# Optimization experiments

Hardware: AMD Instinct MI355X
Metric: run time of the kernel (lower is better)

The kernel has to match this reference:

```python
import math
import jax
import jax.numpy as jnp
from jax import lax
import numpy as np

D_MODEL = 1024
BATCH = 16
SEQ = 2048
DEPTH = 4
DEC_BATCH = 8
DEC_SEQ = 4096

HEAD_DIM = 64
ROPE_THETA = 10000.0
Q_BLOCK = 128
LN_EPS = 1e-5
RMS_EPS = 1e-6
NEG_INF = -1e30

A_HEADS = 4
A_HALF = HEAD_DIM // 2
A_W = A_HEADS * HEAD_DIM

B_HEADS = 6
B_Q_RANK = 256
B_KV_RANK = 128
B_NOPE = 64
B_ROPE = 32
B_V = 64
B_W = B_HEADS * B_V

C_GROUPS = ((128, 1), (512, 4), (2048, 16))
C_HPG = 2
C_HEADS = C_HPG * len(C_GROUPS)
C_W = C_HEADS * HEAD_DIM

COL_A = 3 * A_W
COL_B = B_Q_RANK + B_KV_RANK + B_ROPE
COL_C = 3 * C_W
IN_COLS = COL_A + COL_B + COL_C
MIX_W = A_W + B_W + C_W

N_GROUPS = 4
EXPERTS_PER_GROUP = 8
N_EXPERTS = N_GROUPS * EXPERTS_PER_GROUP
TOP_K_INNER = 2
D_EXPERT = 512
MOE_BLOCK = 128

DN_ALPHA = (2 * DEPTH) ** 0.25
DN_BETA = (8 * DEPTH) ** -0.25


def rope_tables(seq, dim):
    inv_freq = 1.0 / (ROPE_THETA ** (jnp.arange(0, dim, 2, dtype=jnp.float32) / dim))
    ang = jnp.arange(seq, dtype=jnp.float32)[:, None] * inv_freq[None, :]
    return jnp.cos(ang), jnp.sin(ang)


def apply_rope(x, cos, sin):
    shape = (1, x.shape[1]) + (1,) * (x.ndim - 3) + (cos.shape[-1],)
    c = cos.reshape(shape).astype(x.dtype)
    s = sin.reshape(shape).astype(x.dtype)
    x1, x2 = jnp.split(x, 2, axis=-1)
    return jnp.concatenate([x1 * c - x2 * s, x1 * s + x2 * c], axis=-1)


def layer_norm(x, g, b):
    xf = x.astype(jnp.float32)
    mu = jnp.mean(xf, axis=-1, keepdims=True)
    var = jnp.mean(jnp.square(xf - mu), axis=-1, keepdims=True)
    return ((xf - mu) * lax.rsqrt(var + LN_EPS) * g.astype(jnp.float32) + b.astype(jnp.float32)).astype(x.dtype)


def rms_norm(x, g):
    xf = x.astype(jnp.float32)
    ms = jnp.mean(jnp.square(xf), axis=-1, keepdims=True)
    return (xf * lax.rsqrt(ms + RMS_EPS) * g.astype(jnp.float32)).astype(x.dtype)


def to_query_blocks(t):
    b, s = t.shape[:2]
    return jnp.moveaxis(t.reshape((b, s // Q_BLOCK, Q_BLOCK) + t.shape[2:]), 1, 0)


def from_query_blocks(o):
    o = jnp.moveaxis(o, 0, 1)
    return o.reshape((o.shape[0], o.shape[1] * o.shape[2]) + o.shape[3:])


def differential_attention(q, k, v, lam):
    q = q * (A_HALF ** -0.5)

    def block(qb):
        s = jnp.einsum('bqhcd,bkhcd->bchqk', qb, k, preferred_element_type=jnp.float32)
        p = jax.nn.softmax(s, axis=-1)
        w = (p[:, 0] - lam * p[:, 1]).astype(v.dtype)
        return jnp.einsum('bhqk,bkhd->bqhd', w, v)

    return from_query_blocks(lax.map(block, to_query_blocks(q)))


def latent_attention(q_nope, q_rope, k_nope, k_rope, v):
    scale = (B_NOPE + B_ROPE) ** -0.5

    def block(args):
        qn, qr = args
        s = (jnp.einsum('bqhd,bkhd->bhqk', qn, k_nope, preferred_element_type=jnp.float32)
             + jnp.einsum('bqhr,bkr->bhqk', qr, k_rope, preferred_element_type=jnp.float32)) * scale
        p = jax.nn.softmax(s, axis=-1).astype(v.dtype)
        return jnp.einsum('bhqk,bkhd->bqhd', p, v)

    return from_query_blocks(lax.map(block, (to_query_blocks(q_nope), to_query_blocks(q_rope))))


def dilated_window_attention(q, k, v, r, side):
    b, s_len, h, d = q.shape
    L = s_len // r
    nb = -(-L // side)
    lp = nb * side

    def to_sub(t):
        return jnp.swapaxes(t.reshape(b, L, r, h, d), 1, 2).reshape(b * r, L, h, d)

    def from_sub(t):
        rest = t.shape[2:]
        return jnp.swapaxes(t.reshape((b, r, L) + rest), 1, 2).reshape((b, s_len) + rest)

    qs = to_sub(q * (d ** -0.5))
    qs = jnp.pad(qs, ((0, 0), (0, lp - L), (0, 0), (0, 0))).reshape(b * r, nb, side, h, d)
    pad_kv = ((0, 0), (side, lp - L + side), (0, 0), (0, 0))

    def windows(t):
        tb = jnp.pad(to_sub(t), pad_kv).reshape(b * r, nb + 2, side, h, d)
        return jnp.concatenate([tb[:, :-2], tb[:, 1:-1], tb[:, 2:]], axis=2)

    kw, vw = windows(k), windows(v)
    s = jnp.einsum('bnqhd,bnkhd->bnhqk', qs, kw, preferred_element_type=jnp.float32)
    qi = jnp.arange(side)[:, None]
    kt = jnp.arange(3 * side)[None, :]
    rel = kt - side - qi
    kidx = jnp.arange(nb)[:, None, None] * side + kt[None] - side
    valid = (jnp.abs(rel) <= side)[None] & (kidx >= 0) & (kidx < L)
    s = jnp.where(valid[None, :, None], s, NEG_INF)
    lse = jax.nn.logsumexp(s, axis=-1)
    p = jnp.exp(s - lse[..., None]).astype(v.dtype)
    o = jnp.einsum('bnhqk,bnkhd->bnqhd', p, vw).reshape(b * r, lp, h, d)[:, :L]
    lse = jnp.swapaxes(lse, 2, 3).reshape(b * r, lp, h)[:, :L]
    return from_sub(o), from_sub(lse)


def dilated_mixture_attention(q, k, v):
    outs, lses = [], []
    for g, (window, dil) in enumerate(C_GROUPS):
        hs = slice(g * C_HPG, (g + 1) * C_HPG)
        o, l = dilated_window_attention(q[:, :, hs], k[:, :, hs], v[:, :, hs], dil, window // (2 * dil))
        outs.append(o)
        lses.append(l)
    alpha = jax.nn.softmax(jnp.stack(lses), axis=0)
    return jnp.concatenate([o * a[..., None].astype(o.dtype) for o, a in zip(outs, alpha)], axis=2)


def expert_dispatch(xf, eid, ew, w1, w3, w2):
    n, d = xf.shape
    a = n * TOP_K_INNER
    e_flat = eid.reshape(a).astype(jnp.int32)
    order = jnp.argsort(e_flat)
    e_sorted = e_flat[order]
    counts = jnp.bincount(e_flat, length=N_EXPERTS).astype(jnp.int32)
    padded = (counts + MOE_BLOCK - 1) // MOE_BLOCK * MOE_BLOCK
    pad_end = jnp.cumsum(padded)
    pad_start = pad_end - padded
    start = jnp.cumsum(counts) - counts
    dest = pad_start[e_sorted] + jnp.arange(a, dtype=jnp.int32) - start[e_sorted]
    n_blocks = -(-(a + N_EXPERTS * (MOE_BLOCK - 1)) // MOE_BLOCK)
    p_len = n_blocks * MOE_BLOCK
    slot_tok = jnp.full((p_len,), n, jnp.int32).at[dest].set((order // TOP_K_INNER).astype(jnp.int32))
    slot_w = jnp.zeros((p_len,), xf.dtype).at[dest].set(ew.reshape(a)[order].astype(xf.dtype))
    blk_start = jnp.arange(n_blocks, dtype=jnp.int32) * MOE_BLOCK
    blk_exp = jnp.minimum(jnp.searchsorted(pad_end, blk_start, side='right'), N_EXPERTS - 1)
    x_pad = jnp.concatenate([xf, jnp.zeros((1, d), xf.dtype)], axis=0)

    def run(args):
        tok, e = args
        xb = x_pad[tok]
        hid = jax.nn.silu(xb @ w1[e]) * (xb @ w3[e])
        return hid @ w2[e]

    yb = lax.map(run, (slot_tok.reshape(n_blocks, MOE_BLOCK), blk_exp)).reshape(p_len, d)
    y = jnp.zeros((n + 1, d), xf.dtype).at[slot_tok].add(yb * slot_w[:, None])
    return y[:n]


def hierarchical_moe(x, w_coarse, w_fine, w1, w3, w2):
    b, s, d = x.shape
    xf = x.reshape(b * s, d)
    cl = jnp.einsum('nd,dg->ng', xf, w_coarse).astype(jnp.float32)
    cp = jax.nn.softmax(cl, axis=-1)
    grp = jnp.argmax(cl, axis=-1)
    pg = jnp.take_along_axis(cp, grp[:, None], axis=1)[:, 0]
    fl = jnp.einsum('nd,gde->nge', xf, w_fine).astype(jnp.float32)
    fl = jnp.take_along_axis(fl, grp[:, None, None], axis=1)[:, 0]
    tv, ti = lax.top_k(fl, TOP_K_INNER)
    tw = jax.nn.softmax(tv, axis=-1) * pg[:, None]
    eid = grp[:, None] * EXPERTS_PER_GROUP + ti
    return expert_dispatch(xf, eid, tw, w1, w3, w2).reshape(b, s, d)


def encoder_layer(x, layer_idx, rope_a, rope_b, rope_c, w_in, lam_vecs, subln_g, q_norm_g, w_uq,
                  kv_norm_g, w_ukv, w_out, ln1_g, ln1_b, w_coarse, w_fine, w1, w3, w2, ln2_g, ln2_b):
    b, s, _ = x.shape
    h = x @ w_in
    h_a, h_b, h_c = jnp.split(h, [COL_A, COL_A + COL_B], axis=-1)

    qa, ka, va = jnp.split(h_a, 3, axis=-1)
    qa = apply_rope(qa.reshape(b, s, A_HEADS, 2, A_HALF), *rope_a)
    ka = apply_rope(ka.reshape(b, s, A_HEADS, 2, A_HALF), *rope_a)
    va = va.reshape(b, s, A_HEADS, HEAD_DIM)
    lam_init = 0.8 - 0.6 * math.exp(-0.3 * layer_idx)
    lv = lam_vecs.astype(jnp.float32)
    lam = jnp.exp(jnp.sum(lv[0] * lv[1])) - jnp.exp(jnp.sum(lv[2] * lv[3])) + lam_init
    oa = rms_norm(differential_attention(qa, ka, va, lam), subln_g) * (1.0 - lam_init)

    c_q, c_kv, k_rope = jnp.split(h_b, [B_Q_RANK, B_Q_RANK + B_KV_RANK], axis=-1)
    qb = (rms_norm(c_q, q_norm_g) @ w_uq).reshape(b, s, B_HEADS, B_NOPE + B_ROPE)
    q_nope, q_rope = jnp.split(qb, [B_NOPE], axis=-1)
    kvb = (rms_norm(c_kv, kv_norm_g) @ w_ukv).reshape(b, s, B_HEADS, B_NOPE + B_V)
    k_nope, vb = jnp.split(kvb, [B_NOPE], axis=-1)
    ob = latent_attention(q_nope, apply_rope(q_rope, *rope_b), k_nope, apply_rope(k_rope, *rope_b), vb)

    qc, kc, vc = [t.reshape(b, s, C_HEADS, HEAD_DIM) for t in jnp.split(h_c, 3, axis=-1)]
    oc = dilated_mixture_attention(apply_rope(qc, *rope_c), apply_rope(kc, *rope_c), vc)

    mix = jnp.concatenate([oa.reshape(b, s, A_W), ob.reshape(b, s, B_W), oc.reshape(b, s, C_W)], axis=-1) @ w_out
    x = layer_norm(DN_ALPHA * x + mix, ln1_g, ln1_b)
    x = layer_norm(DN_ALPHA * x + hierarchical_moe(x, w_coarse, w_fine, w1, w3, w2), ln2_g, ln2_b)
    return x


def setup_inputs(seed: int = 0) -> dict:
    key = jax.random.key(seed)
    ks = jax.random.split(key, 20)
    f32 = jnp.float32

    def nrm(k, shape, scale):
        return jax.random.normal(k, shape, f32) * scale

    in_scale = np.concatenate([
        np.ones(2 * A_W), np.full(A_W, DN_BETA),
        np.ones(COL_B),
        np.ones(2 * C_W), np.full(C_W, DN_BETA)]).astype(np.float32)
    ukv_scale = np.tile(np.concatenate([np.ones(B_NOPE), np.full(B_V, DN_BETA)]), B_HEADS).astype(np.float32)
    return {
        'x_prompt': nrm(ks[0], (BATCH, SEQ, D_MODEL), 1.0),
        'x_sample': nrm(ks[1], (DEC_BATCH, DEC_SEQ, D_MODEL), 1.0),
        'w_in': nrm(ks[2], (DEPTH, D_MODEL, IN_COLS), D_MODEL ** -0.5) * in_scale,
        'diff_lambda': nrm(ks[3], (DEPTH, 4, A_HALF), 0.1),
        'diff_subln': 1.0 + nrm(ks[4], (DEPTH, HEAD_DIM), 0.1),
        'mla_q_norm': 1.0 + nrm(ks[5], (DEPTH, B_Q_RANK), 0.1),
        'mla_w_uq': nrm(ks[6], (DEPTH, B_Q_RANK, B_HEADS * (B_NOPE + B_ROPE)), B_Q_RANK ** -0.5),
        'mla_kv_norm': 1.0 + nrm(ks[7], (DEPTH, B_KV_RANK), 0.1),
        'mla_w_ukv': nrm(ks[8], (DEPTH, B_KV_RANK, B_HEADS * (B_NOPE + B_V)), B_KV_RANK ** -0.5) * ukv_scale,
        'w_out': nrm(ks[9], (DEPTH, MIX_W, D_MODEL), MIX_W ** -0.5 * DN_BETA),
        'ln1_g': 1.0 + nrm(ks[10], (DEPTH, D_MODEL), 0.1),
        'ln1_b': nrm(ks[11], (DEPTH, D_MODEL), 0.02),
        'moe_w_coarse': nrm(ks[12], (DEPTH, D_MODEL, N_GROUPS), D_MODEL ** -0.5),
        'moe_w_fine': nrm(ks[13], (DEPTH, N_GROUPS, D_MODEL, EXPERTS_PER_GROUP), D_MODEL ** -0.5),
        'moe_w1': nrm(ks[14], (DEPTH, N_EXPERTS, D_MODEL, D_EXPERT), D_MODEL ** -0.5),
        'moe_w3': nrm(ks[15], (DEPTH, N_EXPERTS, D_MODEL, D_EXPERT), D_MODEL ** -0.5 * DN_BETA),
# ... rest of the reference not shown
```

## Files before the change

kernel.hip:

```cpp
#include <hip/hip_runtime.h>
#include <cstdio>
#include <cstdint>

#ifndef OPT_ATTN
#define OPT_ATTN 1
#endif
#ifndef OPT_GEMM
#define OPT_GEMM 1
#endif
#ifndef MK_ONE_LAUNCH
#define MK_ONE_LAUNCH 1
#endif

#define GAS __attribute__((address_space(1)))
#define LAS __attribute__((address_space(3)))
typedef unsigned short bf16_t;
typedef short bf16x8 __attribute__((ext_vector_type(8)));
typedef float f32x4 __attribute__((ext_vector_type(4)));
typedef float f32x2 __attribute__((ext_vector_type(2)));
typedef float f32x16 __attribute__((ext_vector_type(16)));
typedef unsigned u32x4 __attribute__((ext_vector_type(4)));
typedef unsigned u32x2 __attribute__((ext_vector_type(2)));
typedef GAS unsigned gu32;
#define RLX_AGENT __ATOMIC_RELAXED, __HIP_MEMORY_SCOPE_AGENT
// ... 221 lines not shown
    const bf16_t* b1p = B1 + (size_t)r32 * ldb + 8 * hi;
    f32x16 acc0 = {}, acc1 = {};
#pragma unroll 4
    for (int k = 0; k < K; k += 16) {
        const bf16x8 af = *(const bf16x8*)(ap + k), bf0 = *(const bf16x8*)(b0p + k), bf1 = *(const bf16x8*)(b1p + k);
        acc0 = MFMA32(bf0, af, acc0); acc1 = MFMA32(bf1, af, acc1);
    }
#pragma unroll
    for (int g = 0; g < 4; ++g) { const f32x4 v0 = {acc0[4 * g], acc0[4 * g + 1], acc0[4 * g + 2], acc0[4 * g + 3]}, v1 = {acc1[4 * g], acc1[4 * g + 1], acc1[4 * g + 2], acc1[4 * g + 3]};
        E.put(m0 + r32, c0, 8 * g + 4 * hi, v0, v1); }
}
struct IdRows { __device__ __forceinline__ int src(int m) const { return m; } };

__device__ __forceinline__ void store_bf8(bf16_t* p, f32x4 a, f32x4 b) { u32x4 w; w.x = pk2(a.x, a.y); w.y = pk2(a.z, a.w); w.z = pk2(b.x, b.y); w.w = pk2(b.z, b.w); *(u32x4*)p = w; }
__device__ __forceinline__ void store_bf4(bf16_t* p, f32x4 v) { u32x2 w; w.x = pk2(v.x, v.y); w.y = pk2(v.z, v.w); *(u32x2*)p = w; }
struct EpiH {
    static constexpr bool PERM = true;
    bf16_t* H; const float2* rope32; const float2* rope64;
    __device__ __forceinline__ f32x4 xf(int pos, int col, f32x4 v) const {
        if (col < 512 || (col >= HC_KROPE && col < HC_KROPE + 32)) {
            const int j0 = (col & 31) >> 1; const f32x4 cs = *(const f32x4*)(rope32 + pos * 16 + j0);
            f32x4 o; o.x = v.x * cs.x - v.y * cs.y; o.y = v.x * cs.y + v.y * cs.x; o.z = v.z * cs.z - v.w * cs.w; o.w = v.z * cs.w + v.w * cs.z;
            if (col < 256) o = o * SC_A; v = o;
        } else if (col >= HC_CQ && col < HC_CV) {
            const int j0 = ((col - HC_CQ) & 63) >> 1; const f32x4 cs = *(const f32x4*)(rope64 + pos * 32 + j0);
            f32x4 o; o.x = v.x * cs.x - v.y * cs.y; o.y = v.x * cs.y + v.y * cs.x; o.z = v.z * cs.z - v.w * cs.w; o.w = v.z * cs.w + v.w * cs.z;
            if (col < HC_CK) o = o * SC_C; v = o;
        }
        return v;
    }
    __device__ __forceinline__ void put4(int row, int col, f32x4 v) const { store_bf4(H + (size_t)row * HP + col, xf(seqinfo(row).pos, col, v)); }
    __device__ __forceinline__ void put(int row, int c0, int cc, f32x4 v0, f32x4 v1) const { put4(row, c0 + cc, v0); put4(row, c0 + 32 + cc, v1); }
    template <class U> __device__ __forceinline__ void put8(const U&, int row, int col, f32x4 v0, f32x4 v1) const { const int pos = seqinfo(row).pos; store_bf8(H + (size_t)row * HP + col, xf(pos, col, v0), xf(pos, col + 4, v1)); }
};
struct EpiUQ {
    static constexpr bool PERM = true;
    bf16_t* Q; const float* rstd; const float2* rope32;
    __device__ __forceinline__ f32x4 xf(int row, int col, f32x4 v, float rs) const {
        v = v * rs;
        const int t = col % 96;
        if (t >= 64) { const int pos = seqinfo(row).pos; const int j0 = (t - 64) >> 1; const f32x4 cs = *(const f32x4*)(rope32 + pos * 16 + j0);
            f32x4 o; o.x = v.x * cs.x - v.y * cs.y; o.y = v.x * cs.y + v.y * cs.x; o.z = v.z * cs.z - v.w * cs.w; o.w = v.z * cs.w + v.w * cs.z; v = o; }
        return v * SC_B;
    }
    __device__ __forceinline__ void put4(int row, int col, f32x4 v) const { if (col >= 576) return; store_bf4(Q + (size_t)row * QBP + col, xf(row, col, v, rstd[2 * row])); }
    template <class U> __device__ __forceinline__ void put8(const U&, int row, int col, f32x4 v0, f32x4 v1) const { if (col >= 576) return; const float rs = rstd[2 * row]; store_bf8(Q + (size_t)row * QBP + col, xf(row, col, v0, rs), xf(row, col + 4, v1, rs)); }
    __device__ __forceinline__ void put(int row, int c0, int cc, f32x4 v0, f32x4 v1) const { put4(row, c0 + cc, v0); put4(row, c0 + 32 + cc, v1); }
};
struct EpiUKV {
    static constexpr bool PERM = true;
    bf16_t* KV; const float* rstd;
    template <class U> __device__ __forceinline__ void put8(const U&, int row, int col, f32x4 v0, f32x4 v1) const { const float rs = rstd[2 * row + 1]; store_bf8(KV + (size_t)row * KVP + col, v0 * rs, v1 * rs); }
    __device__ __forceinline__ void put4(int row, int col, f32x4 v) const { store_bf4(KV + (size_t)row * KVP + col, v * rstd[2 * row + 1]); }
    __device__ __forceinline__ void put(int row, int c0, int cc, f32x4 v0, f32x4 v1) const { put4(row, c0 + cc, v0); put4(row, c0 + 32 + cc, v1); }
};
struct EpiRes {
    static constexpr bool PERM = false;
    float* X; const float* xp; const float* xs; float* D;
    template <class U> __device__ __forceinline__ void put4(const U&, int row, int col, f32x4 v) const { put4(row, col, v); }
    __device__ __forceinline__ void put4(int row, int col, f32x4 v) const {
        const f32x4* p = (const f32x4*)(X + (size_t)row * DM + col);
        const f32x4 r = xp ? *(const f32x4*)(((row < NTOK_P) ? xp + (size_t)row * DM : xs + (size_t)(row - NTOK_P) * DM) + col) : *p;
        *(f32x4*)(D + (size_t)row * DM + col) = r * DN_ALPHA + v; }
    __device__ __forceinline__ void put(int row, int c0, int cc, f32x4 v0, f32x4 v1) const { put4(row, c0 + cc, v0); put4(row, c0 + 32 + cc, v1); }
};
__device__ __forceinline__ float silu_f(float x) { return x / (1.0f + __expf(-x)); }
struct EpiHid {
    static constexpr bool PERM = true;
    bf16_t* HID;
    __device__ __forceinline__ f32x4 act(f32x4 g, f32x4 u) const { f32x4 o; o.x = silu_f(g.x) * u.x; o.y = silu_f(g.y) * u.y; o.z = silu_f(g.z) * u.z; o.w = silu_f(g.w) * u.w; return o; }
    template <class U> __device__ __forceinline__ void putp8(const U&, int row, int col, f32x4 g0, f32x4 g1, f32x4 u0, f32x4 u1) const { store_bf8(HID + (size_t)row * DEXP + col, act(g0, u0), act(g1, u1)); }
    __device__ __forceinline__ void putp(int row, int col, f32x4 g, f32x4 u) const { f32x4 o; o.x = silu_f(g.x) * u.x; o.y = silu_f(g.y) * u.y; o.z = silu_f(g.z) * u.z; o.w = silu_f(g.w) * u.w; store_bf4(HID + (size_t)row * DEXP + col, o); }
    __device__ __forceinline__ void put(int row, int c0, int cc, f32x4 v0, f32x4 v1) const { putp(row, c0 + cc, v0, v1); }
};
struct EpiY {
    bf16_t* YB; const float* tw; const int* list; int seg0, cnt;
    __device__ __forceinline__ void put4(int row, int col, f32x4 v) const { const int r = row - seg0; if (r >= cnt) return; const int a = list[r]; store_bf4(YB + (size_t)a * DM + col, v * tw[a]); }
    __device__ __forceinline__ void put(int row, int c0, int cc, f32x4 v0, f32x4 v1) const { put4(row, c0 + cc, v0); put4(row, c0 + 32 + cc, v1); }
};

struct EpiYO {
    static constexpr bool PERM = true;
    bf16_t* YB; const float* tw; const int* list; const LAS int* seg;
    template <class U> __device__ __forceinline__ void put8(const U& u, int row, int col, f32x4 v0, f32x4 v1) const {
        const int r = row - __builtin_amdgcn_readfirstlane(seg[u.e]); if (r >= __builtin_amdgcn_readfirstlane(seg[33 + u.e])) return; const int a = list[(size_t)u.e * LIST_CAP + r]; const float w = tw[a]; store_bf8(YB + (size_t)a * DM + col, v0 * w, v1 * w); }
};
template <class Epi>
__device__ __forceinline__ void sg_phase(Frame& F, const bf16_t* A, int lda, const bf16_t* Bt, int ldb, int M, int N, int K, const Epi& E) {
    const int nN = N / 64, items = (M / 32) * nN;
    for (int it = F.gw; it < items; it += F.NGW) { const int mt = it / nN, nt = it - mt * nN;
        sg_tile(A, lda, Bt + (size_t)(nt * 64) * ldb, Bt + (size_t)(nt * 64 + 32) * ldb, ldb, K, mt * 32, nt * 64, E, IdRows(), F.lane); }
}


namespace pg8 {
constexpr int BM = 256, BK = 64, HALF = 128, HTB = HALF * BK * 2, NXCD = 8, WGM = 8;
__host__ __device__ __forceinline__ int lds_byte(int r, int c) { const int st = (r >> 4) * 2 + (c >> 5), rr = r & 15, cc = c & 31, ob = rr * 64 + cc * 2; return st * 1024 + (ob ^ (((ob >> 9) & 1) << 5)); }
__host__ __device__ __forceinline__ void stage_rc(int b, int& R, int& C) { const int st = b / 1024, sb = b % 1024, swz = sb ^ (((sb >> 9) & 1) << 5); R = (st >> 1) * 16 + swz / 64; C = (st & 1) * 32 + (swz % 64) / 2; }
__host__ __device__ __forceinline__ int perm32(int rho) { const int n = rho >> 4, i = rho & 15; return 8 * (i >> 2) + 4 * n + (i & 3); }
struct Unit { int pm, pn, e; const char* a; const char* b; };
__device__ __forceinline__ bool order_next(int i, int G, int c, int nM, int nN, int& pm, int& pn) {
    const int nwg = nM * nN; const long L = (long)i * G + c; if (L >= nwg) return false;
    int wgid = (int)L; { const int q = nwg / NXCD, r = nwg % NXCD, xcd = wgid % NXCD, off = wgid / NXCD; wgid = (xcd < r ? xcd * (q + 1) : r * (q + 1) + (xcd - r) * q) + off; }
    const int nig = WGM * nN, gid = wgid / nig, fm = gid * WGM, gsz = (nM - fm) < WGM ? (nM - fm) : WGM;
    pm = fm + ((wgid % nig) % gsz); pn = (wgid % nig) / gsz; return true;
}
struct DenseSched {
    const char* A; const char* Bt; int nM, nN, G, c; size_t tstepA, tstepB;
    __device__ __forceinline__ void init(const bf16_t* A_, int lda, const bf16_t* Bt_, int M, int N, int K, int G_, int c_) { A = (const char*)A_; Bt = (const char*)Bt_; nM = M / BM; nN = N / BM; G = G_; c = c_; tstepA = (size_t)BM * lda * 2; tstepB = (size_t)BM * K * 2; }
    __device__ __forceinline__ bool next(int i, Unit& u) const { if (!order_next(i, G, c, nM, nN, u.pm, u.pn)) return false; u.e = 0; u.a = A + (size_t)u.pm * tstepA; u.b = Bt + (size_t)u.pn * tstepB; return true; }
    __device__ __forceinline__ unsigned arow(const Unit&, int) const { return 0u; }
};
struct PanelSched {
    const char* A; const char* Bt; int pm, nN; size_t tstepB;
    __device__ __forceinline__ void init(const bf16_t* A_, int lda, const bf16_t* Bt_, int pm_, int N, int K) { pm = pm_; nN = N / BM; A = (const char*)A_ + (size_t)pm_ * BM * lda * 2; Bt = (const char*)Bt_; tstepB = (size_t)BM * K * 2; }
    __device__ __forceinline__ bool next(int i, Unit& u) const { if (i >= nN) return false; u.pm = pm; int pn = i + (pm % nN); if (pn >= nN) pn -= nN; u.pn = pn; u.e = 0; u.a = A; u.b = Bt + (size_t)pn * tstepB; return true; }
    __device__ __forceinline__ unsigned arow(const Unit&, int) const { return 0u; }
};
// ... 85 lines not shown
        for (int a = 0; a < 2; ++a)
#pragma unroll
            for (int b = 0; b < 2; ++b)
#pragma unroll
                for (int m = 0; m < 4; ++m)
#pragma unroll
                    for (int n = 0; n < 2; ++n) acc[a][b][m][n] = (f32x4){0.f, 0.f, 0.f, 0.f};
        cur = nxt; cA = nA; cB = nB; ++ui;
        if (GATHER) {
#pragma unroll
            for (int h = 0; h < 2; ++h)
#pragma unroll
                for (int i = 0; i < 2; ++i) vgc[h][i] = vgn[h][i];
        }
        if (wr == 1) PG8_BAR;
    }
    PG8_WAIT_V(0);
    PG8_BAR;
#undef PG8_SA
#undef PG8_SB
#undef PG8_STAGE
#undef PG8_STAGE_A
#undef PG8_LDA
#undef PG8_LDB
#undef PG8_MMA
#undef PG8_WAIT_V
#undef PG8_WAIT_L
#undef PG8_BAR
#undef PG8_SCHED
}
template <class Epi> struct EpiApply<Epi, false> {
    static __device__ __forceinline__ void run(const Epi& E, const f32x4 (&acc)[2][2][4][2], const Unit& u, int wr, int wc, int fr, int fq) {
#pragma unroll
        for (int ai = 0; ai < 2; ++ai)
#pragma unroll
            for (int m = 0; m < 4; ++m) { const int row = u.pm * BM + ai * HALF + wr * 64 + m * 16 + fr;
#pragma unroll
                for (int bj = 0; bj < 2; ++bj) {
                    if constexpr (Epi::PERM) E.put8(u, row, u.pn * BM + bj * HALF + wc * 32 + 8 * fq, acc[ai][bj][m][0], acc[ai][bj][m][1]);
                    else { E.put4(u, row, u.pn * BM + bj * HALF + wc * 32 + 4 * fq, acc[ai][bj][m][0]); E.put4(u, row, u.pn * BM + bj * HALF + wc * 32 + 16 + 4 * fq, acc[ai][bj][m][1]); } }
            }
    }
};
template <class Epi> struct EpiApply<Epi, true> {
    static __device__ __forceinline__ void run(const Epi& E, const f32x4 (&acc)[2][2][4][2], const Unit& u, int wr, int wc, int fr, int fq) {
#pragma unroll
        for (int ai = 0; ai < 2; ++ai)
#pragma unroll
            for (int m = 0; m < 4; ++m) { const int row = u.pm * BM + ai * HALF + wr * 64 + m * 16 + fr;
                E.putp8(u, row, u.pn * HALF + wc * 32 + 8 * fq, acc[ai][0][m][0], acc[ai][0][m][1], acc[ai][1][m][0], acc[ai][1][m][1]); }
    }
};
}

__device__ __forceinline__ void rowstat_pass(Frame& F, int r_first, int r_stride, int r_end) {
    const bf16_t* H = (const bf16_t*)(F.ws + WS_H); float* rstd = (float*)(F.ws + WS_RSTD);
    for (int m = r_first; m < r_end; m += r_stride) {
        const bf16_t* hr = H + (size_t)m * HP;
        const u32x2 q = *((const u32x2*)(hr + HC_CQ_LAT) + F.lane);
        const unsigned kv = *((const unsigned*)(hr + HC_CKV) + F.lane);
        float a0 = bf2f(q.x & 0xffff), a1 = bf2f(q.x >> 16), a2 = bf2f(q.y & 0xffff), a3 = bf2f(q.y >> 16), b0 = bf2f(kv & 0xffff), b1 = bf2f(kv >> 16);
        const float sq = wave_sum(a0 * a0 + a1 * a1 + a2 * a2 + a3 * a3), sk = wave_sum(b0 * b0 + b1 * b1);
        if (F.lane == 0) { rstd[2 * m] = 1.0f / sqrtf(sq * (1.0f / 256.0f) + RMS_EPS); rstd[2 * m + 1] = 1.0f / sqrtf(sk * (1.0f / 128.0f) + RMS_EPS); }
    }
}
__device__ __forceinline__ void red8(float (&v)[8], int lane) {
    float a[4], b[2], c;
#pragma unroll
    for (int i = 0; i < 4; ++i) a[i] = xpair32(v[i], v[i + 4]);
    { const bool up = (lane & 16) != 0;
#pragma unroll
      for (int i = 0; i < 2; ++i) { const float send = up ? a[i] : a[i + 2], keep = up ? a[i + 2] : a[i]; b[i] = keep + shx<16>(send); } }
    { const bool up = (lane & 8) != 0; const float send = up ? b[0] : b[1], keep = up ? b[1] : b[0]; c = keep + shx<8>(send); }
    c += shx<4>(c); c += shx<2>(c); c += shx<1>(c);
// ... 363 lines not shown
    if (QLDS) {
#pragma unroll
        for (int d0 = 0; d0 < NC; ++d0) *(LAS bf16x8*)(lds + LDS_OST + wid * 8192 + lane * 16 + d0 * 1024) = qr[d0];
        LDS_WAIT();
    }
    int kc = 0, kn1 = 1, kn2 = 2, vpv = 2, vcu = 0, vnx = 1;
    bf16x8 kf[2 * NC], vf[8];
#define AT_SB() __builtin_amdgcn_sched_barrier(0)
#define AT_KRD(so_, d0) do { kf[2 * (d0)] = *(const LAS bf16x8*)(kb[d0] + (so_)); kf[2 * (d0) + 1] = *(const LAS bf16x8*)(kb[d0] + (so_) + 32 * ((2 * (d0) < NK0) ? P0 : 64)); if (QLDS) qr[d0] = *(const LAS bf16x8*)(qb + (d0) * 1024); } while (0)
#define AT_KHEAD(slot) do { const int kp_ = (slot) * SLOTK; AT_KRD(kp_, 0); } while (0)
#define AT_VF(i) ({ const s16x4 lo_ = vtr(vp_ + (((i) >> 2) * 4096 + ((i) & 3) * 1024)), hi_ = vtr(vp_ + (((i) >> 2) * 4096 + ((i) & 3) * 1024 + 512)); (bf16x8){lo_[0], lo_[1], lo_[2], lo_[3], hi_[0], hi_[1], hi_[2], hi_[3]}; })
#define AT_VHEAD(slot) do { const lds_cptr vp_ = vp0 + (slot) * VSLOT; vf[0] = AT_VF(0); vf[4] = AT_VF(4); } while (0)
#define AT_QKM(slot) do { const int kp_ = (slot) * SLOTK; \
        _Pragma("unroll") for (int d0 = 0; d0 < NC; ++d0) { if (d0 + 1 < NC) AT_KRD(kp_, d0 + 1); \
            if (d0 == 0) { S0 = MFMA32(kf[0], qr[0], negm); S1 = MFMA32(kf[1], qr[0], negm); } else { S0 = MFMA32(kf[2 * d0], qr[d0], S0); S1 = MFMA32(kf[2 * d0 + 1], qr[d0], S1); } AT_SB(); } } while (0)
#define AT_PVM(slot) do { const lds_cptr vp_ = vp0 + (slot) * VSLOT; \
        vf[1] = AT_VF(1); vf[5] = AT_VF(5); oa = MFMA32(__builtin_bit_cast(bf16x8, pw0), vf[0], oa); ob = MFMA32(__builtin_bit_cast(bf16x8, pw0), vf[4], ob); AT_SB(); \
        vf[2] = AT_VF(2); vf[6] = AT_VF(6); oa = MFMA32(__builtin_bit_cast(bf16x8, pw1), vf[1], oa); ob = MFMA32(__builtin_bit_cast(bf16x8, pw1), vf[5], ob); AT_SB(); \
        vf[3] = AT_VF(3); vf[7] = AT_VF(7); oa = MFMA32(__builtin_bit_cast(bf16x8, pw2), vf[2], oa); ob = MFMA32(__builtin_bit_cast(bf16x8, pw2), vf[6], ob); AT_SB(); \
        oa = MFMA32(__builtin_bit_cast(bf16x8, pw3), vf[3], oa); ob = MFMA32(__builtin_bit_cast(bf16x8, pw3), vf[7], ob); AT_SB(); } while (0)
    bool resc = false; u32x4 qw0, qw1, qw2, qw3; float sacc = 0.f;
#define AT_PIN(x) asm volatile("" : "+v"(x))
#define AT_DECIDE(first) do { const float rm_ = rowmax(S0, S1); resc = false; \
        if ((first) || __any(rm_ > THR)) { const float dl_ = (first) ? rm_ : __builtin_fmaxf(rm_, 0.f); mhat += dl_; \
            _Pragma("unroll") for (int r = 0; r < 16; ++r) { S0[r] -= dl_; S1[r] -= dl_; negm[r] = -mhat; } asm volatile("" : "+v"(negm)); \
            if (!(first)) { const float f_ = fast_exp2(-dl_); l *= f_; if (hi == 0) wsf[r32] = f_; resc = true; } } } while (0)
#define AT_RESC() do { if (resc) { LDS_WAIT(); \
        _Pragma("unroll") for (int r = 0; r < 16; ++r) { const float g_ = wsf[crow(r, hi)]; oa[r] *= g_; ob[r] *= g_; } LDS_WAIT(); } } while (0)
#define AT_EXP8(S, b, Q) do { \
        _Pragma("unroll") for (int r = 0; r < 8; ++r) S[(b) + r] = fast_exp2(S[(b) + r]); \
        sacc += (S[(b)] + S[(b) + 1]) + (S[(b) + 2] + S[(b) + 3]); sacc += (S[(b) + 4] + S[(b) + 5]) + (S[(b) + 6] + S[(b) + 7]); \
        Q = (u32x4){cvtpk(S[(b)], S[(b) + 1]), cvtpk(S[(b) + 2], S[(b) + 3]), cvtpk(S[(b) + 4], S[(b) + 5]), cvtpk(S[(b) + 6], S[(b) + 7])}; AT_PIN(Q); AT_PIN(sacc); } while (0)
#define AT_EXPALL() do { sacc = 0.f; AT_EXP8(S0, 0, qw0); AT_EXP8(S0, 8, qw1); AT_EXP8(S1, 0, qw2); AT_EXP8(S1, 8, qw3); l += sacc; pw0 = qw0; pw1 = qw1; pw2 = qw2; pw3 = qw3; } while (0)
#define AT_PV_EXP(slot) do { const lds_cptr vp_ = vp0 + (slot) * VSLOT; sacc = 0.f; \
        vf[1] = AT_VF(1); vf[5] = AT_VF(5); oa = MFMA32(__builtin_bit_cast(bf16x8, pw0), vf[0], oa); ob = MFMA32(__builtin_bit_cast(bf16x8, pw0), vf[4], ob); AT_EXP8(S0, 0, qw0); AT_SB(); \
        vf[2] = AT_VF(2); vf[6] = AT_VF(6); oa = MFMA32(__builtin_bit_cast(bf16x8, pw1), vf[1], oa); ob = MFMA32(__builtin_bit_cast(bf16x8, pw1), vf[5], ob); AT_EXP8(S0, 8, qw1); AT_SB(); \
        vf[3] = AT_VF(3); vf[7] = AT_VF(7); oa = MFMA32(__builtin_bit_cast(bf16x8, pw2), vf[2], oa); ob = MFMA32(__builtin_bit_cast(bf16x8, pw2), vf[6], ob); AT_EXP8(S1, 0, qw2); AT_SB(); \
        oa = MFMA32(__builtin_bit_cast(bf16x8, pw3), vf[3], oa); ob = MFMA32(__builtin_bit_cast(bf16x8, pw3), vf[7], ob); AT_EXP8(S1, 8, qw3); AT_SB(); \
        l += sacc; } while (0)
#define AT_STEP_WAIT(t) do { if ((t) + 2 < NT) { if (nd == 3) AT_WAIT_BAR(3); else if (nd == 2) AT_WAIT_BAR(2); else AT_WAIT_BAR(1); } else AT_WAIT_BAR(0); } while (0)
#define AT_ROT() do { const int a_ = kc; kc = kn1; kn1 = kn2; kn2 = a_; const int b_ = vpv; vpv = vcu; vcu = vnx; vnx = b_; } while (0)
    AT_DMA_K(2, kn2); AT_DMA_V(1, vnx);
    AT_KHEAD(kc); AT_SB();
    AT_QKM(kc); AT_DECIDE(true); AT_EXPALL();
    AT_STEP_WAIT(0); AT_ROT();
    for (int t = 1; t < NT; ++t) {
        if (t + 2 < NT) AT_DMA_K(t + 2, kn2);
        if (t + 1 < NT) AT_DMA_V(t + 1, vnx);
        AT_KHEAD(kc); AT_VHEAD(vpv); AT_SB();
        AT_QKM(kc);
        AT_DECIDE(false); AT_SB();
        AT_PV_EXP(vpv);
        AT_RESC();
        pw0 = qw0; pw1 = qw1; pw2 = qw2; pw3 = qw3;
        AT_STEP_WAIT(t); AT_ROT();
    }
    AT_VHEAD(vpv); AT_SB(); AT_PVM(vpv);
    { auto rr = __builtin_amdgcn_permlane32_swap(__float_as_uint(l), __float_as_uint(l), false, false); l = __uint_as_float(rr[0]) + __uint_as_float(rr[1]); }
    o0 = oa; o1 = ob; lsum = l;
#undef AT_DMA_K
#undef AT_DMA_V
#undef AT_SB
#undef AT_KRD
#undef AT_KHEAD
#undef AT_VF
#undef AT_VHEAD
#undef AT_QKM
#undef AT_PVM
#undef AT_PIN
#undef AT_DECIDE
#undef AT_RESC
#undef AT_EXP8
#undef AT_EXPALL
#undef AT_PV_EXP
#undef AT_STEP_WAIT
#undef AT_ROT
}
__device__ __forceinline__ void normalise(LAS unsigned char* lds, int tid, f32x16& o0, f32x16& o1, float lsum) {
    const int lane = tid & 63, r32 = lane & 31, hi = lane >> 5; const int wid = __builtin_amdgcn_readfirstlane(tid >> 6);
    LAS float* wsf = (LAS float*)(lds + LDS_WS) + wid * 64;
    if (hi == 0) wsf[32 + r32] = 1.0f / lsum; LDS_WAIT();
#pragma unroll
    for (int r = 0; r < 16; ++r) { const float g = wsf[32 + crow(r, hi)]; o0[r] *= g; o1[r] *= g; }
    LDS_WAIT();
}
}

struct AttnUnitId { int kind, seq, head, qb; };
__device__ __forceinline__ bool attn_unit_at(int i, int G, int bid, AttnUnitId& u) {
// ... 172 lines not shown
            for (int panel = F.bid; panel < NTOK / 256; panel += F.G) {
                const int r0 = panel * 256;
                if (layer > 0) { ln2_pass(F, args, layer - 1, r0 + F.wave, NWAVES, r0 + 256); local_sync(F); launder(F); }
                { bf16_t* H = (bf16_t*)(F.ws + WS_H); const EpiH E{H, (const float2*)(F.ws + WS_ROPE32), (const float2*)(F.ws + WS_ROPE64)};
                  pg_phase(F, (const bf16_t*)(F.ws + WS_XB), DM, (const bf16_t*)(F.ws + WS_WIN) + (size_t)layer * 2560 * 1024, panel, 2560, 1024, E); }
                local_sync(F); launder(F);
                rowstat_pass(F, r0 + F.wave, NWAVES, r0 + 256);
                local_sync(F); launder(F);
                { bf16_t* H = (bf16_t*)(F.ws + WS_H); const EpiUQ Eq{(bf16_t*)(F.ws + WS_QB), (const float*)(F.ws + WS_RSTD), (const float2*)(F.ws + WS_ROPE32)};
                  pg_phase(F, H + HC_CQ_LAT, HP, (const bf16_t*)(F.ws + WS_WUQ) + (size_t)layer * 768 * 256, panel, 768, 256, Eq); }
                launder(F);
                { bf16_t* H = (bf16_t*)(F.ws + WS_H); const EpiUKV Ek{(bf16_t*)(F.ws + WS_KVB), (const float*)(F.ws + WS_RSTD)};
                  pg_phase(F, H + HC_CKV, HP, (const bf16_t*)(F.ws + WS_WUKV) + (size_t)layer * 768 * 256, panel, 768, 256, Ek); }
                launder(F);
            }
        }
        SEAM(pb + 0);
        if (IN(pb + 1)) { cstat_phase(F); }
        SEAM(pb + 1);
        if (IN(pb + 2)) { attn_ab_phase(F, args, layer); launder(F); sattn_phase(F, args, layer, 10); }
        SEAM(pb + 2);
        if (IN(pb + 3)) {
            for (int panel = F.bid; panel < NTOK / 256; panel += F.G) {
                const int r0 = panel * 256;
                { const EpiRes E{args.out, layer == 0 ? args.x_prompt : nullptr, args.x_sample, args.out};
                  pg_phase(F, (const bf16_t*)(F.ws + WS_MIX), DM, (const bf16_t*)(F.ws + WS_WOUT) + (size_t)layer * 1024 * 1024, panel, 1024, 1024, E); }
                local_sync(F); launder(F);
                ln1_route_pass(F, args, layer, r0 + F.wave, NWAVES, r0 + 256);
                launder(F);
            }
            moe_convert(F, args, layer);
        }
        SEAM(pb + 3);
        if (IN(pb + 4)) { moe_up_opt(F, layer); }
        SEAM(pb + 4);
        if (IN(pb + 5)) { moe_down_opt(F, layer); }
        SEAM(pb + 5);
    }
    if (IN(1 + DEPTH * PH_PER_LAYER)) { ln2_pass(F, args, DEPTH - 1, F.gw, F.NGW, NTOK); }
#else
    for (int layer = 0; layer < DEPTH; ++layer) {
        const int pb = 1 + layer * PH_PER_LAYER;
        if ((PH_MASK & (2 << 0)) && IN(pb + 0)) {   bf16_t* H = (bf16_t*)(F.ws + WS_H);
            const EpiH E{H, (const float2*)(F.ws + WS_ROPE32), (const float2*)(F.ws + WS_ROPE64)};
#if OPT_GEMM
            og_phase(F, (const bf16_t*)(F.ws + WS_XB), DM, (const bf16_t*)(F.ws + WS_WIN) + (size_t)layer * 2560 * 1024, NTOK, 2560, 1024, E);
#ifdef PROBE_DUP_GEMM
            launder(F); og_phase(F, (const bf16_t*)(F.ws + WS_XB), DM, (const bf16_t*)(F.ws + WS_WIN) + (size_t)layer * 2560 * 1024, NTOK, 2560, 1024, E);
#endif
#else
            sg_phase(F, (const bf16_t*)(F.ws + WS_XB), DM, (const bf16_t*)(F.ws + WS_WIN) + (size_t)layer * 2560 * 1024, 1024, NTOK, 2560, 1024, E);
#endif
        }
        SEAM(pb + 0);
        if ((PH_MASK & (2 << 1)) && IN(pb + 1)) { rowstat_pass(F, F.gw, F.NGW, NTOK); cstat_phase(F);
#ifdef PROBE_DUP_CSTAT
            launder(F); rowstat_pass(F, F.gw, F.NGW, NTOK); cstat_phase(F);
#endif
        }
        SEAM(pb + 1);
        if ((PH_MASK & (2 << 2)) && IN(pb + 2)) {
            bf16_t* H = (bf16_t*)(F.ws + WS_H);
            const EpiUQ Eq{(bf16_t*)(F.ws + WS_QB), (const float*)(F.ws + WS_RSTD), (const float2*)(F.ws + WS_ROPE32)};
#if OPT_GEMM
            og_phase(F, H + HC_CQ_LAT, HP, (const bf16_t*)(F.ws + WS_WUQ) + (size_t)layer * 768 * 256, NTOK, 768, 256, Eq);
            launder(F);
#else
            sg_phase(F, H + HC_CQ_LAT, HP, (const bf16_t*)(F.ws + WS_WUQ) + (size_t)layer * 768 * 256, 256, NTOK, 768, 256, Eq);
#endif
// ... 104 lines not shown
```

Before: 11.78 ms.

## Prefetch GEMM epilogue operands and ping-pong attention P registers

```diff
diff --git a/kernel.hip b/kernel.hip
--- a/kernel.hip
+++ b/kernel.hip
@@ -277,6 +277,16 @@
     __device__ __forceinline__ void put4(int row, int col, f32x4 v) const { store_bf4(H + (size_t)row * HP + col, xf(seqinfo(row).pos, col, v)); }
     __device__ __forceinline__ void put(int row, int c0, int cc, f32x4 v0, f32x4 v1) const { put4(row, c0 + cc, v0); put4(row, c0 + 32 + cc, v1); }
     template <class U> __device__ __forceinline__ void put8(const U&, int row, int col, f32x4 v0, f32x4 v1) const { const int pos = seqinfo(row).pos; store_bf8(H + (size_t)row * HP + col, xf(pos, col, v0), xf(pos, col + 4, v1)); }
+    struct Pre { f32x4 c0, c1; };
+    __device__ __forceinline__ static f32x4 rot(f32x4 v, f32x4 cs) { f32x4 o; o.x = v.x * cs.x - v.y * cs.y; o.y = v.x * cs.y + v.y * cs.x; o.z = v.z * cs.z - v.w * cs.w; o.w = v.z * cs.w + v.w * cs.z; return o; }
+    template <class U> __device__ __forceinline__ Pre pre(const U&, int row, int col) const { Pre p; p.c0 = (f32x4){0.f, 0.f, 0.f, 0.f}; p.c1 = p.c0; const int pos = seqinfo(row).pos;
+        if (col < 512 || (col >= HC_KROPE && col < HC_KROPE + 32)) { const f32x4* t = (const f32x4*)(rope32 + pos * 16 + ((col & 31) >> 1)); p.c0 = t[0]; p.c1 = t[1]; }
+        else if (col >= HC_CQ && col < HC_CV) { const f32x4* t = (const f32x4*)(rope64 + pos * 32 + (((col - HC_CQ) & 63) >> 1)); p.c0 = t[0]; p.c1 = t[1]; }
+        return p; }
+    template <class U> __device__ __forceinline__ void fin8(const U&, int row, int col, f32x4 v0, f32x4 v1, const Pre& p) const {
+        if (col < 512 || (col >= HC_KROPE && col < HC_KROPE + 32)) { v0 = rot(v0, p.c0); v1 = rot(v1, p.c1); if (col < 256) { v0 = v0 * SC_A; v1 = v1 * SC_A; } }
+        else if (col >= HC_CQ && col < HC_CV) { v0 = rot(v0, p.c0); v1 = rot(v1, p.c1); if (col < HC_CK) { v0 = v0 * SC_C; v1 = v1 * SC_C; } }
+        store_bf8(H + (size_t)row * HP + col, v0, v1); }
 };
 struct EpiUQ {
     static constexpr bool PERM = true;
@@ -291,6 +301,13 @@
     __device__ __forceinline__ void put4(int row, int col, f32x4 v) const { if (col >= 576) return; store_bf4(Q + (size_t)row * QBP + col, xf(row, col, v, rstd[2 * row])); }
     template <class U> __device__ __forceinline__ void put8(const U&, int row, int col, f32x4 v0, f32x4 v1) const { if (col >= 576) return; const float rs = rstd[2 * row]; store_bf8(Q + (size_t)row * QBP + col, xf(row, col, v0, rs), xf(row, col + 4, v1, rs)); }
     __device__ __forceinline__ void put(int row, int c0, int cc, f32x4 v0, f32x4 v1) const { put4(row, c0 + cc, v0); put4(row, c0 + 32 + cc, v1); }
+    struct Pre { float rs; f32x4 c0, c1; };
+    template <class U> __device__ __forceinline__ Pre pre(const U&, int row, int col) const { Pre p; p.rs = rstd[2 * row]; p.c0 = (f32x4){0.f, 0.f, 0.f, 0.f}; p.c1 = p.c0;
+        if (col < 576 && (col % 96) >= 64) { const f32x4* t = (const f32x4*)(rope32 + seqinfo(row).pos * 16 + (((col % 96) - 64) >> 1)); p.c0 = t[0]; p.c1 = t[1]; }
+        return p; }
+    template <class U> __device__ __forceinline__ void fin8(const U&, int row, int col, f32x4 v0, f32x4 v1, const Pre& p) const { if (col >= 576) return;
+        v0 = v0 * p.rs; v1 = v1 * p.rs; if ((col % 96) >= 64) { v0 = EpiH::rot(v0, p.c0); v1 = EpiH::rot(v1, p.c1); }
+        store_bf8(Q + (size_t)row * QBP + col, v0 * SC_B, v1 * SC_B); }
 };
 struct EpiUKV {
     static constexpr bool PERM = true;
@@ -298,6 +315,9 @@
     template <class U> __device__ __forceinline__ void put8(const U&, int row, int col, f32x4 v0, f32x4 v1) const { const float rs = rstd[2 * row + 1]; store_bf8(KV + (size_t)row * KVP + col, v0 * rs, v1 * rs); }
     __device__ __forceinline__ void put4(int row, int col, f32x4 v) const { store_bf4(KV + (size_t)row * KVP + col, v * rstd[2 * row + 1]); }
     __device__ __forceinline__ void put(int row, int c0, int cc, f32x4 v0, f32x4 v1) const { put4(row, c0 + cc, v0); put4(row, c0 + 32 + cc, v1); }
+    struct Pre { float rs; };
+    template <class U> __device__ __forceinline__ Pre pre(const U&, int row, int) const { Pre p; p.rs = rstd[2 * row + 1]; return p; }
+    template <class U> __device__ __forceinline__ void fin8(const U&, int row, int col, f32x4 v0, f32x4 v1, const Pre& p) const { store_bf8(KV + (size_t)row * KVP + col, v0 * p.rs, v1 * p.rs); }
 };
 struct EpiRes {
     static constexpr bool PERM = false;
@@ -308,6 +328,12 @@
         const f32x4 r = xp ? *(const f32x4*)(((row < NTOK_P) ? xp + (size_t)row * DM : xs + (size_t)(row - NTOK_P) * DM) + col) : *p;
         *(f32x4*)(D + (size_t)row * DM + col) = r * DN_ALPHA + v; }
     __device__ __forceinline__ void put(int row, int c0, int cc, f32x4 v0, f32x4 v1) const { put4(row, c0 + cc, v0); put4(row, c0 + 32 + cc, v1); }
+    struct Pre { f32x4 a, b; };
+    template <class U> __device__ __forceinline__ Pre pre(const U&, int row, int col) const { Pre p;
+        const float* src = xp ? ((row < NTOK_P) ? xp + (size_t)row * DM : xs + (size_t)(row - NTOK_P) * DM) : X + (size_t)row * DM;
+        p.a = *(const f32x4*)(src + col); p.b = *(const f32x4*)(src + col + 16); return p; }
+    template <class U> __device__ __forceinline__ void fin4x2(const U&, int row, int col, f32x4 v0, f32x4 v1, const Pre& p) const {
+        *(f32x4*)(D + (size_t)row * DM + col) = p.a * DN_ALPHA + v0; *(f32x4*)(D + (size_t)row * DM + col + 16) = p.b * DN_ALPHA + v1; }
 };
 __device__ __forceinline__ float silu_f(float x) { return x / (1.0f + __expf(-x)); }
 struct EpiHid {
@@ -329,6 +355,10 @@
     bf16_t* YB; const float* tw; const int* list; const LAS int* seg;
     template <class U> __device__ __forceinline__ void put8(const U& u, int row, int col, f32x4 v0, f32x4 v1) const {
         const int r = row - __builtin_amdgcn_readfirstlane(seg[u.e]); if (r >= __builtin_amdgcn_readfirstlane(seg[33 + u.e])) return; const int a = list[(size_t)u.e * LIST_CAP + r]; const float w = tw[a]; store_bf8(YB + (size_t)a * DM + col, v0 * w, v1 * w); }
+    struct Pre { int a; float w; };
+    template <class U> __device__ __forceinline__ Pre pre(const U& u, int row, int) const { Pre p; p.a = -1; p.w = 0.f;
+        const int r = row - __builtin_amdgcn_readfirstlane(seg[u.e]); if (r < __builtin_amdgcn_readfirstlane(seg[33 + u.e])) { p.a = list[(size_t)u.e * LIST_CAP + r]; p.w = tw[p.a]; } return p; }
+    template <class U> __device__ __forceinline__ void fin8(const U&, int, int col, f32x4 v0, f32x4 v1, const Pre& p) const { if (p.a >= 0) store_bf8(YB + (size_t)p.a * DM + col, v0 * p.w, v1 * p.w); }
 };
 template <class Epi>
 __device__ __forceinline__ void sg_phase(Frame& F, const bf16_t* A, int lda, const bf16_t* Bt, int ldb, int M, int N, int K, const Epi& E) {
@@ -480,14 +510,19 @@
 template <class Epi> struct EpiApply<Epi, false> {
     static __device__ __forceinline__ void run(const Epi& E, const f32x4 (&acc)[2][2][4][2], const Unit& u, int wr, int wc, int fr, int fq) {
 #pragma unroll
-        for (int ai = 0; ai < 2; ++ai)
+        for (int ai = 0; ai < 2; ++ai) {
+            typename Epi::Pre pre[4][2];
 #pragma unroll
             for (int m = 0; m < 4; ++m) { const int row = u.pm * BM + ai * HALF + wr * 64 + m * 16 + fr;
 #pragma unroll
+                for (int bj = 0; bj < 2; ++bj) pre[m][bj] = E.pre(u, row, u.pn * BM + bj * HALF + wc * 32 + (Epi::PERM ? 8 : 4) * fq); }
+#pragma unroll
+            for (int m = 0; m < 4; ++m) { const int row = u.pm * BM + ai * HALF + wr * 64 + m * 16 + fr;
+#pragma unroll
                 for (int bj = 0; bj < 2; ++bj) {
-                    if constexpr (Epi::PERM) E.put8(u, row, u.pn * BM + bj * HALF + wc * 32 + 8 * fq, acc[ai][bj][m][0], acc[ai][bj][m][1]);
-                    else { E.put4(u, row, u.pn * BM + bj * HALF + wc * 32 + 4 * fq, acc[ai][bj][m][0]); E.put4(u, row, u.pn * BM + bj * HALF + wc * 32 + 16 + 4 * fq, acc[ai][bj][m][1]); } }
-            }
+                    if constexpr (Epi::PERM) E.fin8(u, row, u.pn * BM + bj * HALF + wc * 32 + 8 * fq, acc[ai][bj][m][0], acc[ai][bj][m][1], pre[m][bj]);
+                    else E.fin4x2(u, row, u.pn * BM + bj * HALF + wc * 32 + 4 * fq, acc[ai][bj][m][0], acc[ai][bj][m][1], pre[m][bj]); } }
+        }
     }
 };
 template <class Epi> struct EpiApply<Epi, true> {
@@ -917,11 +952,11 @@
         sacc += (S[(b)] + S[(b) + 1]) + (S[(b) + 2] + S[(b) + 3]); sacc += (S[(b) + 4] + S[(b) + 5]) + (S[(b) + 6] + S[(b) + 7]); \
         Q = (u32x4){cvtpk(S[(b)], S[(b) + 1]), cvtpk(S[(b) + 2], S[(b) + 3]), cvtpk(S[(b) + 4], S[(b) + 5]), cvtpk(S[(b) + 6], S[(b) + 7])}; AT_PIN(Q); AT_PIN(sacc); } while (0)
 #define AT_EXPALL() do { sacc = 0.f; AT_EXP8(S0, 0, qw0); AT_EXP8(S0, 8, qw1); AT_EXP8(S1, 0, qw2); AT_EXP8(S1, 8, qw3); l += sacc; pw0 = qw0; pw1 = qw1; pw2 = qw2; pw3 = qw3; } while (0)
-#define AT_PV_EXP(slot) do { const lds_cptr vp_ = vp0 + (slot) * VSLOT; sacc = 0.f; \
-        vf[1] = AT_VF(1); vf[5] = AT_VF(5); oa = MFMA32(__builtin_bit_cast(bf16x8, pw0), vf[0], oa); ob = MFMA32(__builtin_bit_cast(bf16x8, pw0), vf[4], ob); AT_EXP8(S0, 0, qw0); AT_SB(); \
-        vf[2] = AT_VF(2); vf[6] = AT_VF(6); oa = MFMA32(__builtin_bit_cast(bf16x8, pw1), vf[1], oa); ob = MFMA32(__builtin_bit_cast(bf16x8, pw1), vf[5], ob); AT_EXP8(S0, 8, qw1); AT_SB(); \
-        vf[3] = AT_VF(3); vf[7] = AT_VF(7); oa = MFMA32(__builtin_bit_cast(bf16x8, pw2), vf[2], oa); ob = MFMA32(__builtin_bit_cast(bf16x8, pw2), vf[6], ob); AT_EXP8(S1, 0, qw2); AT_SB(); \
-        oa = MFMA32(__builtin_bit_cast(bf16x8, pw3), vf[3], oa); ob = MFMA32(__builtin_bit_cast(bf16x8, pw3), vf[7], ob); AT_EXP8(S1, 8, qw3); AT_SB(); \
+#define AT_PV_EXP(slot, C0, C1, C2, C3, N0, N1, N2, N3) do { const lds_cptr vp_ = vp0 + (slot) * VSLOT; sacc = 0.f; \
+        vf[1] = AT_VF(1); vf[5] = AT_VF(5); oa = MFMA32(__builtin_bit_cast(bf16x8, C0), vf[0], oa); ob = MFMA32(__builtin_bit_cast(bf16x8, C0), vf[4], ob); AT_EXP8(S0, 0, N0); AT_SB(); \
+        vf[2] = AT_VF(2); vf[6] = AT_VF(6); oa = MFMA32(__builtin_bit_cast(bf16x8, C1), vf[1], oa); ob = MFMA32(__builtin_bit_cast(bf16x8, C1), vf[5], ob); AT_EXP8(S0, 8, N1); AT_SB(); \
+        vf[3] = AT_VF(3); vf[7] = AT_VF(7); oa = MFMA32(__builtin_bit_cast(bf16x8, C2), vf[2], oa); ob = MFMA32(__builtin_bit_cast(bf16x8, C2), vf[6], ob); AT_EXP8(S1, 0, N2); AT_SB(); \
+        oa = MFMA32(__builtin_bit_cast(bf16x8, C3), vf[3], oa); ob = MFMA32(__builtin_bit_cast(bf16x8, C3), vf[7], ob); AT_EXP8(S1, 8, N3); AT_SB(); \
         l += sacc; } while (0)
 #define AT_STEP_WAIT(t) do { if ((t) + 2 < NT) { if (nd == 3) AT_WAIT_BAR(3); else if (nd == 2) AT_WAIT_BAR(2); else AT_WAIT_BAR(1); } else AT_WAIT_BAR(0); } while (0)
 #define AT_ROT() do { const int a_ = kc; kc = kn1; kn1 = kn2; kn2 = a_; const int b_ = vpv; vpv = vcu; vcu = vnx; vnx = b_; } while (0)
@@ -929,17 +964,19 @@
     AT_KHEAD(kc); AT_SB();
     AT_QKM(kc); AT_DECIDE(true); AT_EXPALL();
     AT_STEP_WAIT(0); AT_ROT();
-    for (int t = 1; t < NT; ++t) {
-        if (t + 2 < NT) AT_DMA_K(t + 2, kn2);
-        if (t + 1 < NT) AT_DMA_V(t + 1, vnx);
-        AT_KHEAD(kc); AT_VHEAD(vpv); AT_SB();
-        AT_QKM(kc);
-        AT_DECIDE(false); AT_SB();
-        AT_PV_EXP(vpv);
-        AT_RESC();
-        pw0 = qw0; pw1 = qw1; pw2 = qw2; pw3 = qw3;
-        AT_STEP_WAIT(t); AT_ROT();
-    }
+#define AT_STEP(t, C0, C1, C2, C3, N0, N1, N2, N3) do { \
+        if ((t) + 2 < NT) AT_DMA_K((t) + 2, kn2); \
+        if ((t) + 1 < NT) AT_DMA_V((t) + 1, vnx); \
+        AT_KHEAD(kc); AT_VHEAD(vpv); AT_SB(); \
+        AT_QKM(kc); \
+        AT_DECIDE(false); AT_SB(); \
+        AT_PV_EXP(vpv, C0, C1, C2, C3, N0, N1, N2, N3); \
+        AT_RESC(); \
+        AT_STEP_WAIT(t); AT_ROT(); } while (0)
+    int t = 1;
+    for (; t + 1 < NT; t += 2) { AT_STEP(t, pw0, pw1, pw2, pw3, qw0, qw1, qw2, qw3); AT_STEP(t + 1, qw0, qw1, qw2, qw3, pw0, pw1, pw2, pw3); }
+    if (t < NT) { AT_STEP(t, pw0, pw1, pw2, pw3, qw0, qw1, qw2, qw3); pw0 = qw0; pw1 = qw1; pw2 = qw2; pw3 = qw3; }
+#undef AT_STEP
     AT_VHEAD(vpv); AT_SB(); AT_PVM(vpv);
     { auto rr = __builtin_amdgcn_permlane32_swap(__float_as_uint(l), __float_as_uint(l), false, false); l = __uint_as_float(rr[0]) + __uint_as_float(rr[1]); }
     o0 = oa; o1 = ob; lsum = l;
@@ -1178,9 +1215,17 @@
             moe_convert(F, args, layer);
         }
         SEAM(pb + 3);
-        if (IN(pb + 4)) { moe_up_opt(F, layer); }
+        if (IN(pb + 4)) { moe_up_opt(F, layer);
+#ifdef PROBE_DUP_MOE
+            launder(F); moe_up_opt(F, layer);
+#endif
+        }
         SEAM(pb + 4);
-        if (IN(pb + 5)) { moe_down_opt(F, layer); }
+        if (IN(pb + 5)) { moe_down_opt(F, layer);
+#ifdef PROBE_DUP_MOE
+            launder(F); moe_down_opt(F, layer);
+#endif
+        }
         SEAM(pb + 5);
     }
     if (IN(1 + DEPTH * PH_PER_LAYER)) { ln2_pass(F, args, DEPTH - 1, F.gw, F.NGW, NTOK); }
```

Result: no change. 11.63 ms (-1.3%).
